# Performance work log

Hardware: AMD Instinct MI355X
Metric: run time of the kernel (lower is better)

The kernel has to match this reference:

```python
"""Two-layer hybrid decoder trunk with parallel head groups (Hymba-style) and adaLN conditioning.

Each layer:
  mixer sub-layer : h = RMSNorm(x)*(1+scale)+shift ; p = h @ W_in (one combined projection whose
                    columns are partitioned among three head groups)
                    A: chunked causal spatial gating unit (gMLP), 4 heads x 64
                    B: Griffin recurrent block (causal conv4 + RG-LRU), 6 blocks x 64
                    C: RWKV-7 time mixing (data-dependent decay, generalized delta-rule state), 6 heads x 64
                    y = concat(A,B,C) @ W_out ; x = x + gate * y
  channel sub-layer: h = RMSNorm(x)*(1+scale)+shift ; x = x + gate * ConvGLU-FFN(h)
Final RMSNorm.
Inputs : x (BATCH, SEQ, D_MODEL) f32, c (BATCH, D_MODEL) f32, per-layer weights stacked on a DEPTH axis.
Output : (BATCH, SEQ, D_MODEL).
"""
import jax, jax.numpy as jnp
from jax import lax

D_MODEL = 1024
BATCH = 8
SEQ = 4096
DEPTH = 2

HEAD_DIM = 64
D_A = D_MODEL // 4
D_B = 3 * D_MODEL // 8
D_C = 3 * D_MODEL // 8
D_MIX = D_A + D_B + D_C
N_HEADS_A = D_A // HEAD_DIM
N_BLOCKS_B = D_B // HEAD_DIM
N_HEADS_C = D_C // HEAD_DIM
CHUNK = 128
CONV_B = 4
LRU_C = 8.0
LORA_W = 64
LORA_A = 64
LORA_G = 128
D_FF = 2816
CONV_FF = 3
N_MOD = 6
EPS = 1e-6
LN_EPS = 1e-5
GN_EPS = 64e-5
P_A = 2 * D_A
P_B = 2 * D_B
P_C = 3 * D_C + LORA_W + LORA_A + LORA_G
P_IN = P_A + P_B + P_C


def rms_norm(x, g):
    xf = x.astype(jnp.float32)
    y = xf * lax.rsqrt(jnp.mean(xf * xf, axis=-1, keepdims=True) + EPS)
    return (y * g.astype(jnp.float32)).astype(x.dtype)


def causal_dwconv(x, w, b):
    k_w = w.shape[0]
    s = x.shape[1]
    xp = jnp.pad(x, ((0, 0), (k_w - 1, 0), (0, 0)))
    y = b + w[0] * xp[:, 0:s]
    for j in range(1, k_w):
        y = y + w[j] * xp[:, j:j + s]
    return y


def token_shift(x):
    return jnp.pad(x[:, :-1], ((0, 0), (1, 0), (0, 0)))


def chunked_sgu(p, ln_g, ln_b, w_s, b_s):
    z = jax.nn.gelu(p)
    u, v = jnp.split(z, 2, axis=-1)
    vf = v.astype(jnp.float32)
    mu = jnp.mean(vf, axis=-1, keepdims=True)
    var = jnp.mean(jnp.square(vf - mu), axis=-1, keepdims=True)
    v = ((vf - mu) * lax.rsqrt(var + LN_EPS) * ln_g.astype(jnp.float32) + ln_b.astype(jnp.float32)).astype(p.dtype)
    bn, s, _ = v.shape
    v = v.reshape(bn, s // CHUNK, CHUNK, N_HEADS_A, HEAD_DIM)
    mask = jnp.tril(jnp.ones((CHUNK, CHUNK), dtype=bool))
    w = jnp.where(mask, w_s, 0.0)
    mixed = jnp.einsum('hts,bnshd->bnthd', w, v) + b_s.T[None, None, :, :, None]
    return u * mixed.reshape(bn, s, D_A)


def rg_lru_block(p, conv_w, conv_b, w_ra, b_ra, w_ix, b_ix, lam):
    xr, yg = jnp.split(p, 2, axis=-1)
    xr = causal_dwconv(xr, conv_w, conv_b)
    bn, s, _ = xr.shape
    xh = xr.reshape(bn, s, N_BLOCKS_B, HEAD_DIM)
    r = jax.nn.sigmoid(jnp.einsum('bshi,hij->bshj', xh, w_ra).reshape(bn, s, D_B) + b_ra)
    i = jax.nn.sigmoid(jnp.einsum('bshi,hij->bshj', xh, w_ix).reshape(bn, s, D_B) + b_ix)
    log_a = (-LRU_C * r.astype(jnp.float32)) * jax.nn.softplus(-lam.astype(jnp.float32))
    a = jnp.exp(log_a)
    bterm = jnp.sqrt(-jnp.expm1(2.0 * log_a)) * (i * xr).astype(jnp.float32)

    def combine(left, right):
        a1, b1 = left
        a2, b2 = right
        return a1 * a2, a2 * b1 + b2

    _, h = lax.associative_scan(combine, (a, bterm), axis=1)
    return jax.nn.gelu(yg) * h.astype(p.dtype)


def rwkv7_time_mix(p, mu, w0, w2, a0, a2, g2, k_k, k_a, r_k, ln_w, ln_b):
    p = p + (token_shift(p) - p) * mu
    r, k, v, xw, xa, xg = jnp.split(
        p, [D_C, 2 * D_C, 3 * D_C, 3 * D_C + LORA_W, 3 * D_C + LORA_W + LORA_A], axis=-1)
    w = -jax.nn.softplus(-(w0 + jnp.tanh(xw) @ w2)) - 0.5
    decay = jnp.exp(-jnp.exp(w.astype(jnp.float32)))
    a = jax.nn.sigmoid(a0 + xa @ a2)
    g = jax.nn.sigmoid(xg) @ g2
    bn, s, _ = r.shape

    def heads(t):
        return t.astype(jnp.float32).reshape(bn, s, N_HEADS_C, HEAD_DIM)

    kk = heads(k * k_k)
    kk = kk * lax.rsqrt(jnp.maximum(jnp.sum(kk * kk, axis=-1, keepdims=True), 1e-24))
    k = k * (1.0 + (a - 1.0) * k_a)
    rh, kh, vh, wh, ah = heads(r), heads(k), heads(v), heads(decay), heads(a)

    def step(state, inp):
        r_t, w_t, k_t, v_t, kk_t, a_t = inp
        sa = jnp.einsum('bhvk,bhk->bhv', state, kk_t)
        state = (state * w_t[:, :, None, :]
                 - sa[..., :, None] * (kk_t * a_t)[..., None, :]
                 + v_t[..., :, None] * k_t[..., None, :])
        return state, jnp.einsum('bhvk,bhk->bhv', state, r_t)

    seq_first = [jnp.moveaxis(t, 1, 0) for t in (rh, wh, kh, vh, kk, ah)]
    state0 = jnp.zeros((bn, N_HEADS_C, HEAD_DIM, HEAD_DIM), jnp.float32)
    _, out = lax.scan(step, state0, tuple(seq_first))
    out = jnp.moveaxis(out, 0, 1)
    mean = jnp.mean(out, axis=-1, keepdims=True)
    var = jnp.mean(jnp.square(out - mean), axis=-1, keepdims=True)
    out = ((out - mean) * lax.rsqrt(var + GN_EPS) * ln_w.astype(jnp.float32).reshape(N_HEADS_C, HEAD_DIM)
           + ln_b.astype(jnp.float32).reshape(N_HEADS_C, HEAD_DIM))
    bonus = jnp.sum(rh * kh * r_k.astype(jnp.float32), axis=-1, keepdims=True) * vh
    out = (out + bonus).reshape(bn, s, D_C).astype(p.dtype)
    return out * g


def conv_glu_ffn(h, w_up, conv_w, conv_b, w_down):
    gate, val = jnp.split(h @ w_up, 2, axis=-1)
    gate = causal_dwconv(gate, conv_w, conv_b)
    return (jax.nn.silu(gate) * val) @ w_down


def setup_inputs(seed: int = 0) -> dict:
    key = jax.random.key(seed)
    ks = jax.random.split(key, 40)
    f32 = jnp.float32
    nrm = lambda k, shape, s: jax.random.normal(k, shape, f32) * s
    L = DEPTH
    u_a = jax.random.uniform(ks[15], (L, D_B), f32, 0.9, 0.999)
    s_a = u_a ** (1.0 / LRU_C)
    return {
        "x": nrm(ks[0], (BATCH, SEQ, D_MODEL), 1.0),
        "c": nrm(ks[1], (BATCH, D_MODEL), 1.0),
        "w_mod": nrm(ks[2], (L, D_MODEL, N_MOD * D_MODEL), 0.5 * D_MODEL ** -0.5),
        "b_mod": nrm(ks[3], (L, N_MOD * D_MODEL), 0.02),
        "norm_mix": 1.0 + nrm(ks[4], (L, D_MODEL), 0.02),
        "w_in": nrm(ks[5], (L, D_MODEL, P_IN), D_MODEL ** -0.5),
        "w_out": nrm(ks[6], (L, D_MIX, D_MODEL), D_MIX ** -0.5),
        "sgu_ln_g": 1.0 + nrm(ks[7], (L, D_A), 0.02),
        "sgu_ln_b": nrm(ks[8], (L, D_A), 0.02),
        "sgu_w": nrm(ks[9], (L, N_HEADS_A, CHUNK, CHUNK), 0.05),
        "sgu_b": 1.0 + nrm(ks[10], (L, N_HEADS_A, CHUNK), 0.02),
        "lru_conv_w": nrm(ks[11], (L, CONV_B, D_B), CONV_B ** -0.5),
        "lru_conv_b": nrm(ks[12], (L, D_B), 0.02),
        "lru_w_a": nrm(ks[13], (L, N_BLOCKS_B, HEAD_DIM, HEAD_DIM), HEAD_DIM ** -0.5),
        "lru_b_a": nrm(ks[14], (L, D_B), 0.02),
        "lru_w_x": nrm(ks[16], (L, N_BLOCKS_B, HEAD_DIM, HEAD_DIM), HEAD_DIM ** -0.5),
        "lru_b_x": nrm(ks[17], (L, D_B), 0.02),
        "lru_lambda": jnp.log(s_a) - jnp.log1p(-s_a),
        "rwkv_mu": jax.random.uniform(ks[18], (L, P_C), f32, 0.0, 1.0),
        "rwkv_w0": jax.random.uniform(ks[19], (L, D_C), f32, -6.0, -1.0),
        "rwkv_w2": nrm(ks[20], (L, LORA_W, D_C), 0.5 * LORA_W ** -0.5),
        "rwkv_a0": nrm(ks[21], (L, D_C), 0.1),
        "rwkv_a2": nrm(ks[22], (L, LORA_A, D_C), 0.5 * LORA_A ** -0.5),
        "rwkv_g2": nrm(ks[23], (L, LORA_G, D_C), LORA_G ** -0.5),
        "rwkv_k_k": 0.85 + nrm(ks[24], (L, D_C), 0.02),
        "rwkv_k_a": 1.0 + nrm(ks[25], (L, D_C), 0.02),
        "rwkv_r_k": nrm(ks[26], (L, N_HEADS_C, HEAD_DIM), 0.1),
        "rwkv_ln_w": 1.0 + nrm(ks[27], (L, D_C), 0.02),
        "rwkv_ln_b": nrm(ks[28], (L, D_C), 0.02),
        "norm_ffn": 1.0 + nrm(ks[29], (L, D_MODEL), 0.02),
        "ffn_w_up": nrm(ks[30], (L, D_MODEL, 2 * D_FF), D_MODEL ** -0.5),
        "ffn_conv_w": nrm(ks[31], (L, CONV_FF, D_FF), CONV_FF ** -0.5),
        "ffn_conv_b": nrm(ks[32], (L, D_FF), 0.02),
        "ffn_w_down": nrm(ks[33], (L, D_FF, D_MODEL), D_FF ** -0.5),
        "norm_final": 1.0 + nrm(ks[34], (D_MODEL,), 0.02),
    }


def reference(x, c, w_mod, b_mod, norm_mix, w_in, w_out,
              sgu_ln_g, sgu_ln_b, sgu_w, sgu_b,
              lru_conv_w, lru_conv_b, lru_w_a, lru_b_a, lru_w_x, lru_b_x, lru_lambda,
              rwkv_mu, rwkv_w0, rwkv_w2, rwkv_a0, rwkv_a2, rwkv_g2, rwkv_k_k, rwkv_k_a,
              rwkv_r_k, rwkv_ln_w, rwkv_ln_b,
              norm_ffn, ffn_w_up, ffn_conv_w, ffn_conv_b, ffn_w_down, norm_final):
    c_act = jax.nn.silu(c)
    for l in range(DEPTH):
        mod = c_act @ w_mod[l] + b_mod[l]
        sh1, sc1, gt1, sh2, sc2, gt2 = [m[:, None, :] for m in jnp.split(mod, N_MOD, axis=-1)]
        h = rms_norm(x, norm_mix[l]) * (1.0 + sc1) + sh1
        p = h @ w_in[l]
        p_a, p_b, p_c = jnp.split(p, [P_A, P_A + P_B], axis=-1)
        y_a = chunked_sgu(p_a, sgu_ln_g[l], sgu_ln_b[l], sgu_w[l], sgu_b[l])
        y_b = rg_lru_block(p_b, lru_conv_w[l], lru_conv_b[l], lru_w_a[l], lru_b_a[l],
                           lru_w_x[l], lru_b_x[l], lru_lambda[l])
        y_c = rwkv7_time_mix(p_c, rwkv_mu[l], rwkv_w0[l], rwkv_w2[l], rwkv_a0[l], rwkv_a2[l],
                             rwkv_g2[l], rwkv_k_k[l], rwkv_k_a[l], rwkv_r_k[l],
                             rwkv_ln_w[l], rwkv_ln_b[l])
        y = jnp.concatenate([y_a, y_b, y_c], axis=-1) @ w_out[l]
        x = x + gt1 * y
        h = rms_norm(x, norm_ffn[l]) * (1.0 + sc2) + sh2
        x = x + gt2 * conv_glu_ffn(h, ffn_w_up[l], ffn_conv_w[l], ffn_conv_b[l], ffn_w_down[l])
    return rms_norm(x, norm_final)
```

## Files before the change

### kernel.hip

```cpp
#include <hip/hip_runtime.h>
#include <hip/hip_cooperative_groups.h>
#include <cstdio>
#include <cstdint>
namespace pg8 {
#define PG8_LAS __attribute__((address_space(3)))
typedef unsigned short bf16_t;
typedef short bf16x8 __attribute__((ext_vector_type(8)));
typedef float f32x4 __attribute__((ext_vector_type(4)));
typedef unsigned u32x4 __attribute__((ext_vector_type(4)));
constexpr int BM = 256, BK = 64, HALF = 128, HTB = HALF * BK * 2  , STAGE_BYTES = 8 * HTB, NXCD = 8, WGM = 8;

__host__ __device__ __forceinline__ int lds_byte(int r, int c) { const int st = (r >> 4) * 2 + (c >> 5), rr = r & 15, cc = c & 31, ob = rr * 64 + cc * 2; return st * 1024 + (ob ^ (((ob >> 9) & 1) << 5)); }
__host__ __device__ __forceinline__ void stage_rc(int b, int& R, int& C) { const int st = b / 1024, sb = b % 1024, swz = sb ^ (((sb >> 9) & 1) << 5); R = (st >> 1) * 16 + swz / 64; C = (st & 1) * 32 + (swz % 64) / 2; }
__host__ __device__ __forceinline__ int perm32(int rho) { const int n = rho >> 4, i = rho & 15; return 8 * (i >> 2) + 4 * n + (i & 3); }

struct Unit { int pm, pn; };
struct Gemm { const bf16_t* A; const bf16_t* Bt; int M, N, K; };

struct StaticOrder {
    int nM, nN, nwg, G, c;
    __host__ __device__ void init(int M, int N, int G_, int c_) { nM = M / BM; nN = N / BM; nwg = nM * nN; G = G_; c = c_; }
    __host__ __device__ bool next(int i, Unit& u) const {
        const long L = (long)i * G + c; if (L >= nwg) return false;
        int wgid = (int)L; { const int q = nwg / NXCD, r = nwg % NXCD, xcd = wgid % NXCD, off = wgid / NXCD; wgid = (xcd < r ? xcd * (q + 1) : r * (q + 1) + (xcd - r) * q) + off; }
        const int nig = WGM * nN, gid = wgid / nig, fm = gid * WGM, gsz = (nM - fm) < WGM ? (nM - fm) : WGM;
        u.pm = fm + ((wgid % nig) % gsz); u.pn = (wgid % nig) / gsz; return true;
    }
    __device__ __forceinline__ void a_ready(const Unit&) const {}
    __device__ __forceinline__ void done(const Unit&) const {}
};

__device__ __forceinline__ unsigned cvt_pk_bf16(float lo, float hi) { unsigned r; asm volatile("v_cvt_pk_bf16_f32 %0, %1, %2" : "=v"(r) : "v"(lo), "v"(hi)); return r; }
typedef float f32x2 __attribute__((ext_vector_type(2)));
__device__ __forceinline__ f32x2 gelu_pk(f32x2 v) {
    const f32x2 av = __builtin_elementwise_abs(v), d = av * 0.2316418882f + 1.0f;
    f32x2 t; t.x = __builtin_amdgcn_rcpf(d.x); t.y = __builtin_amdgcn_rcpf(d.y);
    f32x2 q = t * 0.5307027145f + (-0.7265760135f); q = q * t + 0.7107068705f; q = q * t + (-0.142248368f); q = q * t + 0.127414796f; q = q * t;
    const f32x2 s = (v * v) * (-0.72134752044f);
    f32x2 e; e.x = __builtin_amdgcn_exp2f(s.x); e.y = __builtin_amdgcn_exp2f(s.y);
    const f32x2 m = v * (q * e), r = v - m;
    f32x2 o; o.x = v.x < 0.f ? m.x : r.x; o.y = v.y < 0.f ? m.y : r.y; return o;
}

template <int ACT  > struct EpiBf16 {
    static constexpr bool PERM = true, AFTER_DRAIN = false; static_assert(ACT == 0 || ACT == 1, "EpiBf16: ACT is 0 (none) or 1 (gelu_pk)");
    bf16_t* O; int ldc; const float* bias; int split_cols; size_t split_stride; float scale0;
    __device__ __forceinline__ void operator()(const f32x4 (&acc)[2][2][4][2], const Unit& u, int wr, int wc, int fr, int fq) const {
        const int row0 = u.pm * BM + wr * 64 + fr; int colt = u.pn * BM; bf16_t* base = O;
        float sc = 1.f; if (split_cols) { const int t = colt / split_cols; base += (size_t)t * split_stride; colt -= t * split_cols; if (t == 0) sc = scale0; }
        const int col0 = colt + wc * 32 + 8 * fq, bcol0 = u.pn * BM + wc * 32 + 8 * fq;
        f32x4 bv[2][2];
#pragma unroll
        for (int bj = 0; bj < 2; ++bj)
#pragma unroll
            for (int n = 0; n < 2; ++n) bv[bj][n] = bias ? *(const f32x4*)(bias + bcol0 + bj * HALF + 4 * n) : (f32x4){0.f, 0.f, 0.f, 0.f};
#pragma unroll
        for (int ai = 0; ai < 2; ++ai)
#pragma unroll
            for (int m = 0; m < 4; ++m) { bf16_t* rowp = base + (size_t)(row0 + ai * HALF + m * 16) * ldc + col0;
#pragma unroll
                for (int bj = 0; bj < 2; ++bj) { f32x4 v0 = acc[ai][bj][m][0] + bv[bj][0], v1 = acc[ai][bj][m][1] + bv[bj][1];
                    if (ACT == 1) { f32x2 a = gelu_pk((f32x2){v0[0], v0[1]}), b = gelu_pk((f32x2){v0[2], v0[3]}), c = gelu_pk((f32x2){v1[0], v1[1]}), d = gelu_pk((f32x2){v1[2], v1[3]});
                        v0 = (f32x4){a.x, a.y, b.x, b.y}; v1 = (f32x4){c.x, c.y, d.x, d.y}; }
                    v0 = v0 * sc; v1 = v1 * sc; u32x4 w; w.x = cvt_pk_bf16(v0[0], v0[1]); w.y = cvt_pk_bf16(v0[2], v0[3]); w.z = cvt_pk_bf16(v1[0], v1[1]); w.w = cvt_pk_bf16(v1[2], v1[3]);
                    *(u32x4*)(rowp + bj * HALF) = w; } }
    }
};

typedef unsigned u32x2v __attribute__((ext_vector_type(2)));

struct EpiRes {
    static constexpr bool PERM = false, AFTER_DRAIN = false;
    const float* base; float* out; int ldc; const float* gate; int gate_ld; int rows_per_batch;
    __device__ __forceinline__ void operator()(const f32x4 (&acc)[2][2][4][2], const Unit& u, int wr, int wc, int fr, int fq) const {
        const int row0 = u.pm * BM + wr * 64 + fr, col0 = u.pn * BM + wc * 32 + 4 * fq;
        const float* gp = gate + (size_t)((u.pm * BM) / rows_per_batch) * gate_ld + col0;
        f32x4 gv[2][2];
#pragma unroll
        for (int bj = 0; bj < 2; ++bj)
#pragma unroll
            for (int n = 0; n < 2; ++n) gv[bj][n] = *(const f32x4*)(gp + bj * HALF + n * 16);
        f32x4 pre[3][2][2];
#define ER_LOAD(slot, g_) do { const size_t off_ = (size_t)(row0 + ((g_) >> 2) * HALF + ((g_) & 3) * 16) * ldc + col0; _Pragma("unroll") for (int bj = 0; bj < 2; ++bj) _Pragma("unroll") for (int n = 0; n < 2; ++n) pre[slot][bj][n] = *(const f32x4*)(base + off_ + bj * HALF + n * 16); } while (0)
        ER_LOAD(0, 0); ER_LOAD(1, 1);
#pragma unroll
        for (int g = 0; g < 8; ++g) { const int ai = g >> 2, m = g & 3; const size_t off = (size_t)(row0 + ai * HALF + m * 16) * ldc + col0;
            if (g + 2 < 8) ER_LOAD((g + 2) % 3, g + 2);
#pragma unroll
            for (int bj = 0; bj < 2; ++bj)
#pragma unroll
                for (int n = 0; n < 2; ++n) *(f32x4*)(out + off + bj * HALF + n * 16) = pre[g % 3][bj][n] + gv[bj][n] * acc[ai][bj][m][n]; }
#undef ER_LOAD
    }
};
struct EpiGV {
    static constexpr bool PERM = true, AFTER_DRAIN = false;
    bf16_t* G; bf16_t* V; int ldc;
    __device__ __forceinline__ void operator()(const f32x4 (&acc)[2][2][4][2], const Unit& u, int wr, int wc, int fr, int fq) const {
        const int row0 = u.pm * BM + wr * 64 + fr, col0 = u.pn * HALF + wc * 32 + 8 * fq;
#pragma unroll
        for (int ai = 0; ai < 2; ++ai)
#pragma unroll
            for (int m = 0; m < 4; ++m) { const size_t off = (size_t)(row0 + ai * HALF + m * 16) * ldc + col0;
#pragma unroll
                for (int bj = 0; bj < 2; ++bj) { const f32x4 v0 = acc[ai][bj][m][0], v1 = acc[ai][bj][m][1];
                    u32x4 w; w.x = cvt_pk_bf16(v0[0], v0[1]); w.y = cvt_pk_bf16(v0[2], v0[3]); w.z = cvt_pk_bf16(v1[0], v1[1]); w.w = cvt_pk_bf16(v1[2], v1[3]);
                    *(u32x4*)((bj ? V : G) + off) = w; } }
    }
};

__device__ __forceinline__ float xrow16_sum(float x) {
    auto s = __builtin_amdgcn_permlane16_swap(__float_as_uint(x), __float_as_uint(x), false, false);
    x = __uint_as_float(s[0]) + __uint_as_float(s[1]);
    auto t = __builtin_amdgcn_permlane32_swap(__float_as_uint(x), __float_as_uint(x), false, false);
    return __uint_as_float(t[0]) + __uint_as_float(t[1]);
}
__device__ __forceinline__ void load_rstd8(const float* SS, int row0, int fq, float inv_n, float eps, float (&rstd)[8]) {
    f32x4 p[8];
#pragma unroll
    for (int g = 0; g < 8; ++g) p[g] = *(const f32x4*)(SS + (size_t)(row0 + (g >> 2) * HALF + (g & 3) * 16) * 16 + 4 * fq);
#pragma unroll
    for (int g = 0; g < 8; ++g) rstd[g] = __builtin_amdgcn_rsqf(xrow16_sum((p[g][0] + p[g][1]) + (p[g][2] + p[g][3])) * inv_n + eps);
}
struct EpiResNorm {
    static constexpr bool PERM = false, AFTER_DRAIN = false;
    const float* base; float* out; int ldc; const float* gate; int gate_ld; int rows_per_batch; bf16_t* XS; const float* gamma; const float* sc; float* SS;
    __device__ __forceinline__ void operator()(const f32x4 (&acc)[2][2][4][2], const Unit& u, int wr, int wc, int fr, int fq) const {
        const int row0 = u.pm * BM + wr * 64 + fr, col0 = u.pn * BM + wc * 32 + 4 * fq;
        const int b = (u.pm * BM) / rows_per_batch;
        const float* gp = gate + (size_t)b * gate_ld + col0; const float* sp = sc + (size_t)b * gate_ld + col0;
        f32x4 gv[2][2], gs[2][2];
#pragma unroll
        for (int bj = 0; bj < 2; ++bj)
#pragma unroll
            for (int n = 0; n < 2; ++n) { gv[bj][n] = *(const f32x4*)(gp + bj * HALF + n * 16); gs[bj][n] = *(const f32x4*)(gamma + col0 + bj * HALF + n * 16) * (*(const f32x4*)(sp + bj * HALF + n * 16) + 1.f); }
        f32x4 pre[3][2][2];
#define ER_LOAD(slot, g_) do { const size_t off_ = (size_t)(row0 + ((g_) >> 2) * HALF + ((g_) & 3) * 16) * ldc + col0; _Pragma("unroll") for (int bj = 0; bj < 2; ++bj) _Pragma("unroll") for (int n = 0; n < 2; ++n) pre[slot][bj][n] = *(const f32x4*)(base + off_ + bj * HALF + n * 16); } while (0)
        ER_LOAD(0, 0); ER_LOAD(1, 1);
#pragma unroll
        for (int g = 0; g < 8; ++g) { const int ai = g >> 2, m = g & 3; const size_t off = (size_t)(row0 + ai * HALF + m * 16) * ldc + col0;
            if (g + 2 < 8) ER_LOAD((g + 2) % 3, g + 2);
            float ssq = 0.f;
#pragma unroll
            for (int bj = 0; bj < 2; ++bj)
#pragma unroll
                for (int n = 0; n < 2; ++n) { const f32x4 o = pre[g % 3][bj][n] + gv[bj][n] * acc[ai][bj][m][n];
                    *(f32x4*)(out + off + bj * HALF + n * 16) = o;
                    const f32x4 xs = o * gs[bj][n]; u32x2v w; w.x = cvt_pk_bf16(xs[0], xs[1]); w.y = cvt_pk_bf16(xs[2], xs[3]);
                    *(u32x2v*)(XS + off + bj * HALF + n * 16) = w;
                    ssq += (o[0] * o[0] + o[1] * o[1]) + (o[2] * o[2] + o[3] * o[3]); }
            ssq = xrow16_sum(ssq);
            if (fq == 0) SS[(size_t)(row0 + ai * HALF + m * 16) * 16 + 4 * u.pn + wc] = ssq; }
#undef ER_LOAD
    }
};
struct EpiBf16N {
    static constexpr bool PERM = true, AFTER_DRAIN = false;
    bf16_t* O; int ldc; const float* SS; const float* SW; int sw_ld; int rows_per_batch;
    __device__ __forceinline__ void operator()(const f32x4 (&acc)[2][2][4][2], const Unit& u, int wr, int wc, int fr, int fq) const {
        const int row0 = u.pm * BM + wr * 64 + fr, col0 = u.pn * BM + wc * 32 + 8 * fq;
        float rstd[8]; load_rstd8(SS, row0, fq, 1.f / 1024.f, 1e-6f, rstd);
        const float* swp = SW + (size_t)((u.pm * BM) / rows_per_batch) * sw_ld + col0;
        f32x4 sw[2][2];
#pragma unroll
        for (int bj = 0; bj < 2; ++bj)
#pragma unroll
            for (int n = 0; n < 2; ++n) sw[bj][n] = *(const f32x4*)(swp + bj * HALF + 4 * n);
#pragma unroll
        for (int ai = 0; ai < 2; ++ai)
#pragma unroll
            for (int m = 0; m < 4; ++m) { bf16_t* rowp = O + (size_t)(row0 + ai * HALF + m * 16) * ldc + col0; const float rs = rstd[ai * 4 + m];
#pragma unroll
                for (int bj = 0; bj < 2; ++bj) { const f32x4 v0 = acc[ai][bj][m][0] * rs + sw[bj][0], v1 = acc[ai][bj][m][1] * rs + sw[bj][1];
                    u32x4 w; w.x = cvt_pk_bf16(v0[0], v0[1]); w.y = cvt_pk_bf16(v0[2], v0[3]); w.z = cvt_pk_bf16(v1[0], v1[1]); w.w = cvt_pk_bf16(v1[2], v1[3]);
                    *(u32x4*)(rowp + bj * HALF) = w; } }
    }
};

template <int CTRL> __device__ __forceinline__ float dpp_keep(float old, float src) {
    return __builtin_bit_cast(float, __builtin_amdgcn_update_dpp(__builtin_bit_cast(int, old), __builtin_bit_cast(int, src), CTRL, 0xf, 0xf, false)); }
template <int CTRL> __device__ __forceinline__ float dpp_mov(float src) { return __builtin_bit_cast(float, __builtin_amdgcn_mov_dpp(__builtin_bit_cast(int, src), CTRL, 0xf, 0xf, true)); }
struct EpiGLU {
    static constexpr bool PERM = true, AFTER_DRAIN = false;
    bf16_t* H; int ldc; const float* cw; const float* cb; float* TG; float* HG; float* HV; PG8_LAS float* tail;
    const float* SS; const float* SW; int sw_ld; int rows_per_batch;
    __device__ __forceinline__ void operator()(const f32x4 (&acc)[2][2][4][2], const Unit& u, int wr, int wc, int fr, int fq) const {
        asm volatile("" : "+v"(fr), "+v"(fq));
        const int row0 = u.pm * BM + wr * 64 + fr, cl = wc * 32 + 8 * fq, col0 = u.pn * HALF + cl;
        f32x4 (&ac)[2][2][4][2] = const_cast<f32x4 (&)[2][2][4][2]>(acc);
        { float rstd[8]; load_rstd8(SS, row0, fq, 1.f / 1024.f, 1e-6f, rstd);
          const float* swp = SW + (size_t)((u.pm * BM) / rows_per_batch) * sw_ld + u.pn * BM + cl;
#pragma unroll
          for (int bj = 0; bj < 2; ++bj)
#pragma unroll
              for (int n = 0; n < 2; ++n) { const f32x4 swv = *(const f32x4*)(swp + bj * HALF + 4 * n);
#pragma unroll
                  for (int ai = 0; ai < 2; ++ai)
#pragma unroll
                      for (int m = 0; m < 4; ++m) ac[ai][bj][m][n] = ac[ai][bj][m][n] * rstd[ai * 4 + m] + swv; } }
#define GN(ai_, m_, n_) (acc[ai_][0][m_][n_])
#define VN(ai_, m_, n_) (acc[ai_][1][m_][n_])
        if (fr >= 14) {
#pragma unroll
            for (int ai = 0; ai < 2; ++ai)
#pragma unroll
                for (int n = 0; n < 2; ++n) *(PG8_LAS f32x4*)(tail + ((ai * 2 + wr) * 2 + (fr - 14)) * 128 + cl + 4 * n) = GN(ai, 3, n);
            if (wr == 1) {
#pragma unroll
                for (int n = 0; n < 2; ++n) *(f32x4*)(TG + ((size_t)u.pm * 2 + (fr - 14)) * ldc + col0 + 4 * n) = GN(1, 3, n);
            }
        }
        if (wr == 0 && fr < 2) {
// ... 436 lines not shown

__device__ __forceinline__ void norm0_phase(Frame& F, const float* X, const float* gamma, const float* mod_l, int sc_idx, bf16* XS) {
    const int gw = F.vcu * NWAVES + F.wave, NGW = F.G * NWAVES, lane = opaque_tid() & 63;
    f32x4 g[4], nx[4];
#pragma unroll
    for (int j = 0; j < 4; ++j) g[j] = *(const f32x4*)(gamma + 4 * (lane + 64 * j));
    if (gw < M) {
#pragma unroll
        for (int j = 0; j < 4; ++j) nx[j] = ((const f32x4*)(X + (size_t)gw * DM) + lane)[64 * j];
    }
    for (int m = gw; m < M; m += NGW) {
        f32x4 v[4]; float s = 0.f;
#pragma unroll
        for (int j = 0; j < 4; ++j) { v[j] = nx[j]; s += (v[j][0] * v[j][0] + v[j][1] * v[j][1]) + (v[j][2] * v[j][2] + v[j][3] * v[j][3]); }
        if (m + NGW < M) {
#pragma unroll
            for (int j = 0; j < 4; ++j) nx[j] = ((const f32x4*)(X + (size_t)(m + NGW) * DM) + lane)[64 * j];
        }
        const float* mb = mod_l + (size_t)(m >> 12) * NMOD + sc_idx * DM;
        f32x4 sc[4];
#pragma unroll
        for (int j = 0; j < 4; ++j) sc[j] = *(const f32x4*)(mb + 4 * (lane + 64 * j));
        const float tot = wave_sum(s);
        u32x2* o8 = (u32x2*)(XS + (size_t)m * DM) + lane;
#pragma unroll
        for (int j = 0; j < 4; ++j) o8[64 * j] = pack4(v[j] * g[j] * (sc[j] + 1.f));
        if (lane < 4) *(f32x4*)(F.SS + (size_t)m * 16 + 4 * lane) = (f32x4){lane == 0 ? tot : 0.f, 0.f, 0.f, 0.f};
    }
}
__device__ __forceinline__ void sw_phase(Frame& F) {
    const int tid = opaque_tid(), lane = tid & 63;
    const int gw = F.vcu * NWAVES + F.wave, NGW = F.G * NWAVES;
    LAS float* shl = (LAS float*)F.lds;
    for (int i = tid; i < NL * 2 * NB * DM / 4; i += NWAVES * 64) { const int e = 4 * i, k = e & 1023, b = (e >> 10) & 7, wh = (e >> 13) & 1, l = e >> 14;
        *(LAS f32x4*)(shl + e) = *(const f32x4*)(F.MOD + (size_t)(l * NB + b) * NMOD + (wh ? 3 : 0) * DM + k); }
    __syncthreads();
    constexpr int NT = NL * (PINP + DUP);
    for (int t = gw; t < NT; t += NGW) {
        const int l = t / (PINP + DUP), r = t - l * (PINP + DUP), wh = r >= PINP ? 1 : 0, n = r - wh * PINP;
        const bf16* wrow = (wh ? F.WUP + ((size_t)l * DUP + n) * DM : F.WIN + ((size_t)l * PINP + n) * DM) + 16 * lane;
        const u32x4 wa = *(const u32x4*)(wrow), wb = *(const u32x4*)(wrow + 8);
        float w[16] = {bflo(wa.x), bfhi(wa.x), bflo(wa.y), bfhi(wa.y), bflo(wa.z), bfhi(wa.z), bflo(wa.w), bfhi(wa.w), bflo(wb.x), bfhi(wb.x), bflo(wb.y), bfhi(wb.y), bflo(wb.z), bfhi(wb.z), bflo(wb.w), bfhi(wb.w)};
        float res = 0.f;
#pragma unroll
        for (int b = 0; b < NB; ++b) { const LAS float* sp = shl + ((l * 2 + wh) * NB + b) * DM + 16 * lane; float a = 0.f;
#pragma unroll
            for (int j = 0; j < 4; ++j) { const f32x4 sv = *(const LAS f32x4*)(sp + 4 * j); a += (sv[0] * w[4 * j] + sv[1] * w[4 * j + 1]) + (sv[2] * w[4 * j + 2] + sv[3] * w[4 * j + 3]); }
            a = wave_sum(a); if (lane == b) res = a; }
        if (lane < NB) { float* dst = wh ? F.SW2 + ((size_t)(l * NB + lane)) * DUP + n : F.SW1 + ((size_t)(l * NB + lane)) * PINP + n; *dst = res; }
    }
    __syncthreads();
}

#define LDS_BAR() do { asm volatile("s_waitcnt lgkmcnt(0)" ::: "memory"); __builtin_amdgcn_s_barrier(); asm volatile("" ::: "memory"); } while (0)
template <int PARTS  >
__device__ __forceinline__ void mix_chunk(Frame& F, const int l, const int ch) {
    const int wave = F.wave;
    const int n = ch & 31; const size_t r0 = (size_t)ch * 128;
    const bf16* P = F.P; bf16* Y = F.HY;
    LAS unsigned char* lds = F.lds;
#ifndef MK_MIXDUP
#define MK_MIXDUP 0
#endif
    if (PARTS & 1) for (int mrep = 0; mrep <= ((MK_MIXDUP) & 1); ++mrep) {
        if (mrep) LDS_BAR();
        const int tid = opaque_tid(), lane = tid & 63, r = lane & 31, hh = lane >> 5;
        LAS bf16* VT = (LAS bf16*)lds;
        LAS f32x2* ST = (LAS f32x2*)(lds + 69632);
        const int t = tid & 127, q = __builtin_amdgcn_readfirstlane(tid >> 7);
        const bf16* src = P + (r0 + t) * PINP + 256 + 64 * q;
        float v[64]; float s = 0.f, ss = 0.f;
#pragma unroll
        for (int i = 0; i < 8; ++i) { const u32x4 w = *(const u32x4*)(src + 8 * i);
            const float e0 = fgelu(bflo(w.x)), e1 = fgelu(bfhi(w.x)), e2 = fgelu(bflo(w.y)), e3 = fgelu(bfhi(w.y)), e4 = fgelu(bflo(w.z)), e5 = fgelu(bfhi(w.z)), e6 = fgelu(bflo(w.w)), e7 = fgelu(bfhi(w.w));
            v[8 * i + 0] = e0; v[8 * i + 1] = e1; v[8 * i + 2] = e2; v[8 * i + 3] = e3; v[8 * i + 4] = e4; v[8 * i + 5] = e5; v[8 * i + 6] = e6; v[8 * i + 7] = e7;
            s += ((e0 + e1) + (e2 + e3)) + ((e4 + e5) + (e6 + e7)); ss += ((e0 * e0 + e1 * e1) + (e2 * e2 + e3 * e3)) + ((e4 * e4 + e5 * e5) + (e6 * e6 + e7 * e7)); }
        ST[q * 128 + t] = (f32x2){s, ss};
        LDS_BAR();
        const f32x2 a0 = ST[t], a1 = ST[128 + t], a2 = ST[256 + t], a3 = ST[384 + t];
        const float mean = ((a0.x + a1.x) + (a2.x + a3.x)) * (1.f / 256.f), ex2 = ((a0.y + a1.y) + (a2.y + a3.y)) * (1.f / 256.f);
        const float rstd = __builtin_amdgcn_rsqf(fmaxf(ex2 - mean * mean, 0.f) + 1e-5f);
        const float* lg = F.sgu_ln_g + l * DA + 64 * q; const float* lb = F.sgu_ln_b + l * DA + 64 * q;
#pragma unroll
        for (int i = 0; i < 64; ++i) VT[(64 * q + i) * 136 + t] = f2bf((v[i] - mean) * rstd * lg[i] + lb[i]);
        LDS_BAR();
        const int h = wave >> 1, dh = wave & 1;
        const bf16* Wg = F.SGUW + (size_t)(l * 4 + h) * 128 * 128;
        const LAS bf16* vrow = VT + (64 * h + 32 * dh + r) * 136 + 8 * hh;
#pragma unroll 1
        for (int tb = 0; tb < 4; ++tb) {
            f32x16 acc;
#pragma unroll
            for (int i = 0; i < 16; ++i) acc[i] = 0.f;
            const bf16* wrow = Wg + (size_t)(32 * tb + r) * 128 + 8 * hh;
#pragma unroll 2
            for (int ks = 0; ks < 2 * (tb + 1); ++ks) {
                const bf16x8 a = *(const LAS bf16x8*)(vrow + 16 * ks);
                const bf16x8 b = *(const bf16x8*)(wrow + 16 * ks);
                acc = __builtin_amdgcn_mfma_f32_32x32x16_bf16(a, b, acc, 0, 0, 0);
            }
            const int tt = 32 * tb + r; const size_t row = r0 + tt;
            const float bias = F.sgu_b[(l * 4 + h) * 128 + tt];
            u32x2 uq[4];
#pragma unroll
            for (int g = 0; g < 4; ++g) uq[g] = *(const u32x2*)(P + row * PINP + 64 * h + 32 * dh + 8 * g + 4 * hh);
#pragma unroll
// ... 183 lines not shown
    constexpr int BUFF = 5 * CS * 64 + CS * 16;
    constexpr int OPF = CS * 16 * 16;
    constexpr int NCK = SEQ / CS;
    LAS float* buf = (LAS float*)F.lds;
    LAS float* opart = buf + 2 * BUFF;
    const size_t base = (size_t)b * SEQ * DC + 64 * h;
    if (tid >= 256) {
        const int lt = tid - 256, st = lt >> 4, q = lt & 15, vst = lt >> 2, vq = lt & 3;
        const size_t go = base + (size_t)st * DC + 4 * q;
        const bf16* gKK = F.KK + go; const bf16* gBV = F.BV + go; const bf16* gK = F.K + go; const bf16* gR = F.R + go; const bf16* gW = F.LD + go;
        const bf16* gV = F.V + base + (size_t)vst * DC + 16 * qt + 4 * vq;
        const int fg = lt >> 6, frow = (lt >> 2) & 15, fqd = lt & 3;
        bf16* gO = F.O + base + 16 * qt + (size_t)(4 * fg + fqd) * DC + frow;
        const bool ldv = lt < CS * 4;
        u32x2 kk0, bv0, k0, r0, v0 = (u32x2){0u, 0u}, kk1, bv1, k1, r1, v1 = (u32x2){0u, 0u}, kk2, bv2, k2, r2, v2 = (u32x2){0u, 0u}, w0, w1, w2;
#define SC_LOAD(S, ck) do { const size_t _o = (size_t)(ck) * CS * DC; kk##S = *(const u32x2*)(gKK + _o); bv##S = *(const u32x2*)(gBV + _o); k##S = *(const u32x2*)(gK + _o); r##S = *(const u32x2*)(gR + _o); \
        w##S = *(const u32x2*)(gW + _o); if (ldv) v##S = *(const u32x2*)(gV + _o); } while (0)
#define SC_STORE(S, bb) do { LAS float* _b = (bb) + st * 64 + 4 * q; *(LAS f32x4*)(_b) = unpack4(kk##S); { const f32x4 ld_ = unpack4(w##S); *(LAS f32x4*)(_b + CS * 64) = (f32x4){fexp(ld_[0]), fexp(ld_[1]), fexp(ld_[2]), fexp(ld_[3])}; } *(LAS f32x4*)(_b + 2 * CS * 64) = unpack4(bv##S); \
        *(LAS f32x4*)(_b + 3 * CS * 64) = unpack4(k##S); *(LAS f32x4*)(_b + 4 * CS * 64) = unpack4(r##S); if (ldv) { const f32x4 vv_ = unpack4(v##S); LAS float* _v = (bb) + 5 * CS * 64 + (4 * vq) * CS + vst; _v[0] = vv_[0]; _v[CS] = vv_[1]; _v[2 * CS] = vv_[2]; _v[3 * CS] = vv_[3]; } } while (0)
#define SC_FLUSH(ckf) do { const LAS f32x4* pp = (const LAS f32x4*)(opart + ((ckf) & 1) * OPF + fg * 1024 + 64 * frow + 16 * fqd); \
        f32x4 sm = (pp[0] + pp[1]) + (pp[2] + pp[3]); \
        _Pragma("unroll") for (int e_ = 0; e_ < 4; ++e_) { float x_ = sm[e_]; x_ += dppf<0xB1>(x_); x_ += dppf<0x4E>(x_); sm[e_] = x_; } \
        gO[(size_t)(ckf) * CS * DC] = f2bf(fqd == 0 ? sm[0] : (fqd == 1 ? sm[1] : (fqd == 2 ? sm[2] : sm[3]))); } while (0)
#define SC_ITER(S, c) do { if ((c) > 0) SC_FLUSH((c) - 1); if ((c) + 1 < NCK) SC_STORE(S, buf + (((c) + 1) & 1) * BUFF); if ((c) + 4 < NCK) SC_LOAD(S, (c) + 4); SC_BAR(); } while (0)
        SC_LOAD(0, 0); SC_LOAD(1, 1); SC_LOAD(2, 2); SC_STORE(0, buf); SC_LOAD(0, 3);
        SC_BAR();
        for (int ck = 0; ck < NCK; ck += 3) {
            SC_ITER(1, ck);
            if (ck + 1 < NCK) SC_ITER(2, ck + 1);
            if (ck + 2 < NCK) SC_ITER(0, ck + 2);
        }
        SC_FLUSH(NCK - 1);
#undef SC_ITER
#undef SC_LOAD
#undef SC_STORE
#undef SC_FLUSH
    } else {
        const int gl = tid & 15, row = tid >> 4;
#define SC_READ(T, cbp, tt) do { T.kk = *(const LAS f32x4*)((cbp) + (tt) * 64 + 4 * gl); T.w = *(const LAS f32x4*)((cbp) + CS * 64 + (tt) * 64 + 4 * gl); T.bb = *(const LAS f32x4*)((cbp) + 2 * CS * 64 + (tt) * 64 + 4 * gl); \
        T.k = *(const LAS f32x4*)((cbp) + 3 * CS * 64 + (tt) * 64 + 4 * gl); T.r = *(const LAS f32x4*)((cbp) + 4 * CS * 64 + (tt) * 64 + 4 * gl); } while (0)
        struct StepIn { f32x4 kk, w, bb, k, r; };
        SC_BAR();
        f32x2 sA = (f32x2){0.f, 0.f}, sB = (f32x2){0.f, 0.f};
        for (int ck = 0; ck < NCK; ++ck) {
            const LAS float* cb = buf + (ck & 1) * BUFF; LAS float* op = opart + (ck & 1) * OPF;
            StepIn sin[3];
            f32x4 vr[4], oq;
#pragma unroll
            for (int j = 0; j < 4; ++j) vr[j] = *(const LAS f32x4*)(cb + 5 * CS * 64 + row * CS + 4 * j);
            SC_READ(sin[0], cb, 0); SC_READ(sin[1], cb, 1);
#pragma unroll
            for (int tt = 0; tt < CS; ++tt) {
                if (tt + 2 < CS) SC_READ(sin[(tt + 2) % 3], cb, tt + 2);
                __builtin_amdgcn_sched_barrier(0);
                const StepIn& cur = sin[tt % 3];
                const f32x2 kkA = (f32x2){cur.kk[0], cur.kk[1]}, kkB = (f32x2){cur.kk[2], cur.kk[3]};
                f32x2 d2 = sA * kkA; d2 = sB * kkB + d2;
                const float p = red16(d2[0] + d2[1]);
                const float vv = vr[tt >> 2][tt & 3];
                const f32x2 uA = (f32x2){cur.k[0], cur.k[1]} * vv, uB = (f32x2){cur.k[2], cur.k[3]} * vv;
                sA = sA * (f32x2){cur.w[0], cur.w[1]} + uA; sB = sB * (f32x2){cur.w[2], cur.w[3]} + uB;
                sA = sA - (f32x2){cur.bb[0], cur.bb[1]} * p; sB = sB - (f32x2){cur.bb[2], cur.bb[3]} * p;
                f32x2 o2 = sA * (f32x2){cur.r[0], cur.r[1]}; o2 = sB * (f32x2){cur.r[2], cur.r[3]} + o2;
                oq[tt & 3] = o2[0] + o2[1];
                if ((tt & 3) == 3) *(LAS f32x4*)(op + (tt >> 2) * 1024 + 4 * tid) = oq;
            }
            SC_BAR();
        }
#undef SC_READ
    }
#undef SC_BAR
}
__device__ __forceinline__ void lru_fin_chunk(Frame& F, const int ch) {
    const int tid = opaque_tid(); if (tid >= 384) return;
    const int q = tid % 96, rs = tid / 96, b = ch >> 5, n = ch & 31;
    f32x4 hin = (f32x4){0.f, 0.f, 0.f, 0.f};
    for (int j = 0; j < n; ++j) { const f32x4 a = *(const f32x4*)(F.LRUSA + (size_t)(b * 32 + j) * DB + 4 * q), hh = *(const f32x4*)(F.LRUSH + (size_t)(b * 32 + j) * DB + 4 * q); hin = a * hin + hh; }
    bf16* Y = F.HY;
    for (int t0 = rs; t0 < 128; t0 += 32) {
        u32x2 a1[8], a2[8];
#pragma unroll
        for (int i = 0; i < 8; ++i) { const size_t row = (size_t)ch * 128 + t0 + 4 * i; a1[i] = *(const u32x2*)(Y + row * DM + 256 + 4 * q); a2[i] = *(const u32x2*)(F.Q2 + row * DB + 4 * q); }
#pragma unroll
        for (int i = 0; i < 8; ++i) { const size_t row = (size_t)ch * 128 + t0 + 4 * i; *(u32x2*)(Y + row * DM + 256 + 4 * q) = pack4(unpack4(a1[i]) + unpack4(a2[i]) * hin); }
    }
}
__device__ __forceinline__ void rwkv_fin_phase(Frame& F, const int l) {
    const int gw = F.vcu * NWAVES + F.wave, NGW = F.G * NWAVES, lane = opaque_tid() & 63, sub = lane >> 4, q = lane & 15;
    bf16* Y = F.HY;
    struct FinIn { u32x2 ov, r, k, v, g; };
#define FIN_LOAD(T, idx_) do { const int m_ = (idx_) / 6, h_ = (idx_) - 6 * m_; const size_t o_ = (size_t)m_ * DC + 64 * h_ + 4 * q; T.ov = *(const u32x2*)(F.O + o_); T.r = *(const u32x2*)(F.R + o_); T.k = *(const u32x2*)(F.K + o_); \
        T.v = *(const u32x2*)(F.V + o_); T.g = *(const u32x2*)(Y + (size_t)m_ * DM + 640 + 64 * h_ + 4 * q); } while (0)
    FinIn fin[2];
    constexpr int NIT = (M * 6) / (256 * NWAVES * 4);
    const int idx0 = gw * 4 + sub, stride = NGW * 4;
    if (NGW * 4 * NIT != M * 6) return;
    FIN_LOAD(fin[0], idx0);
#pragma unroll 2
    for (int it = 0; it < NIT; ++it) {
        const int idx = idx0 + it * stride;
        if (it + 1 < NIT) { if (it & 1) FIN_LOAD(fin[0], idx + stride); else FIN_LOAD(fin[1], idx + stride); }
        const FinIn& T = (it & 1) ? fin[1] : fin[0];
        const int m = idx / 6, h = idx - 6 * m; const int n4 = 64 * h + 4 * q;
        const f32x4 ov = unpack4(T.ov);
        const float mean = red16((ov[0] + ov[1]) + (ov[2] + ov[3])) * (1.f / 64.f);
        const f32x4 d = ov - mean;
        const float var = red16((d[0] * d[0] + d[1] * d[1]) + (d[2] * d[2] + d[3] * d[3])) * (1.f / 64.f);
// ... 87 lines not shown
}
__global__ void __launch_bounds__(NWAVES * 64, 2) mk_fwd(Args args) {
    extern __shared__ __attribute__((aligned(16))) unsigned char lds_raw[];
    LAS unsigned char* const lds = (LAS unsigned char*)lds_raw;
    for (int u = threadIdx.x; u < (LDS_BYTES - LDSCTL_OFF) / 4; u += NWAVES * 64) ((LAS unsigned*)(lds + LDSCTL_OFF))[u] = 0u;
    __syncthreads();
#if MK_MODE == 2
    XcdBarrier bar = xcd_barrier_post((unsigned*)((gu32*)(args.ws + WS_CTL) + CW_BAR), (volatile LAS unsigned*)(lds + MISC_OFF) + 8);
#define GRID_BAR() xcd_barrier(bar)
#elif MK_MODE == 1
    cg::grid_group grid = cg::this_grid();
#define GRID_BAR() grid.sync()
#else
#define GRID_BAR() do { } while (0)
#endif
    const int lo = args.ph_lo, hi = args.ph_hi;
#define IN(k) (lo <= (k) && (k) < hi)
#ifndef MK_PHMASK
#define MK_PHMASK 0xFFF
#endif
#define EN(t) (((MK_PHMASK) >> (t)) & 1)
#ifndef MK_DUPMASK
#define MK_DUPMASK 0
#endif
#define REP2(t) (((MK_DUPMASK) >> (t)) & 1)
#define SEAM(k) do { if (IN(k) && IN((k) + 1)) GRID_BAR(); } while (0)
#define PH_BEGIN(t, k) if (EN(t) && IN(k)) { for (int rep = 0; rep <= REP2(t); ++rep) { if (rep) GRID_BAR(); Frame F; frame_init(F, lds); \
        const float* mod_l = F.MOD + (size_t)l * NB * NMOD; const float* Xin = (l == 0) ? F.x : F.out; (void)mod_l; (void)Xin;
#define PH_END(k) } } SEAM(k);

    { const int l = 0; PH_BEGIN(0, 0) p0_prologue(F); PH_END(0) }
    for (int l = 0; l < NL; ++l) {
        const int pb = 1 + 10 * l;
        if (l == 0) { PH_BEGIN(1, pb + 0) sw_phase(F); norm0_phase(F, F.x, F.norm_mix, mod_l, 1, F.HY); PH_END(pb + 0) }
        PH_BEGIN(2, pb + 1) pg8::Gemm g{F.HY, F.WIN + (size_t)l * PINP * DM, M, PINP, DM}; pg8::StaticOrder S; S.init(M, PINP, F.G, (int)blockIdx.x);
            pg8::EpiBf16N E{F.P, PINP, F.SS, F.SW1 + (size_t)l * NB * PINP, PINP, SEQ};
            pg8::gemm_phase<pg8::EpiBf16N, pg8::StaticOrder, true, true>(F.lds, g, S, E); PH_END(pb + 1)
        PH_BEGIN(3, pb + 2) for (int ch = F.vcu; ch < M / 128; ch += F.G) mix_chunk<4>(F, l, ch); PH_END(pb + 2)
        PH_BEGIN(4, pb + 3)
            if (F.G >= 256) { if (F.vcu < 192) rwkv_scan_item(F, F.vcu); else if (rep == 0) for (int ch = F.vcu - 192; ch < M / 128; ch += F.G - 192) mix_chunk<3>(F, l, ch); }
            else { for (int it = F.vcu; it < 192; it += F.G) { rwkv_scan_item(F, it); __syncthreads(); } if (rep == 0) for (int ch = F.vcu; ch < M / 128; ch += F.G) mix_chunk<3>(F, l, ch); }
        PH_END(pb + 3)
        PH_BEGIN(5, pb + 4) for (int ch = F.vcu; ch < M / 128; ch += F.G) lru_fin_chunk(F, ch); rwkv_fin_phase(F, l); PH_END(pb + 4)
        PH_BEGIN(6, pb + 5) pg8::Gemm g{F.HY, F.WOUT + (size_t)l * DM * DM, M, DM, DM}; pg8::StaticOrder S; S.init(M, DM, F.G, (int)blockIdx.x);
            pg8::EpiResNorm E{Xin, F.out, DM, mod_l + 2 * DM, NMOD, SEQ, F.P, F.norm_ffn + l * DM, mod_l + 4 * DM, F.SS};
            pg8::gemm_phase<pg8::EpiResNorm, pg8::StaticOrder, true, true>(F.lds, g, S, E); PH_END(pb + 5)
        PH_BEGIN(8, pb + 7) pg8::Gemm g{F.P, F.WUP + (size_t)l * DUP * DM, M, DUP, DM}; pg8::StaticOrder S; S.init(M, DUP, F.G, (int)blockIdx.x);
            pg8::EpiGLU E{F.UV, DFF, F.ffn_conv_w + (size_t)l * 3 * DFF, F.ffn_conv_b + (size_t)l * DFF, F.TG, F.HG, F.HV, (LAS float*)(F.lds + TAIL_OFF), F.SS, F.SW2 + (size_t)l * NB * DUP, DUP, SEQ};
            pg8::gemm_phase<pg8::EpiGLU, pg8::StaticOrder, true, true>(F.lds, g, S, E); PH_END(pb + 7)
        PH_BEGIN(9, pb + 8) ffn_fix_phase(F, l); PH_END(pb + 8)
        PH_BEGIN(10, pb + 9) pg8::Gemm g{F.UV, F.WDN + (size_t)l * DM * DFF, M, DM, DFF}; pg8::StaticOrder S; S.init(M, DM, F.G, (int)blockIdx.x);
            if (l + 1 < NL) { pg8::EpiResNorm E{F.out, F.out, DM, mod_l + 5 * DM, NMOD, SEQ, F.HY, F.norm_mix + (l + 1) * DM, mod_l + (size_t)NB * NMOD + 1 * DM, F.SS};
                pg8::gemm_phase<pg8::EpiResNorm, pg8::StaticOrder, true, true>(F.lds, g, S, E); }
            else { pg8::EpiRes E{F.out, F.out, DM, mod_l + 5 * DM, NMOD, SEQ};
                pg8::gemm_phase<pg8::EpiRes, pg8::StaticOrder, true, true>(F.lds, g, S, E); } PH_END(pb + 9)
    }
    { const int l = 0; PH_BEGIN(11, NPHASE - 1) final_norm_phase(F, F.out, F.norm_final); PH_END(NPHASE - 1) }
#undef IN
#undef SEAM
}

extern "C" void kernel_launch(void* const* d_in, const int* in_sizes, int n_in, void* d_out, int out_size, void* d_ws, size_t ws_size, hipStream_t stream) {
    static int grid = 0;
    if (grid == 0) {
        if (n_in != 35 || in_sizes[0] != M * DM || out_size != M * DM || ws_size < WS_END) { fprintf(stderr, "kernel_launch: unexpected shapes (n_in %d, in0 %d, out %d, ws %zu); nothing launched\n", n_in, n_in > 0 ? in_sizes[0] : -1, out_size, ws_size); grid = -1; return; }
        int dev = 0, cus = 0, per_cu = 0;
        if (hipGetDevice(&dev) != hipSuccess || hipDeviceGetAttribute(&cus, hipDeviceAttributeMultiprocessorCount, dev) != hipSuccess) { grid = -1; return; }
        if (hipFuncSetAttribute((const void*)mk_fwd, hipFuncAttributeMaxDynamicSharedMemorySize, LDS_BYTES) != hipSuccess) { fprintf(stderr, "kernel_launch: hipFuncSetAttribute failed\n"); grid = -1; return; }
        if (hipOccupancyMaxActiveBlocksPerMultiprocessor(&per_cu, (const void*)mk_fwd, NWAVES * 64, LDS_BYTES) != hipSuccess || per_cu < 1) { fprintf(stderr, "kernel_launch: occupancy query says %d blocks per CU\n", per_cu); per_cu = 1; }
        (void)hipGetLastError();
        grid = cus;
    }
    if (grid < 0) return;
    Args a{};
    for (int i = 0; i < 35; ++i) a.in[i] = (const float*)d_in[i];
    a.out = (float*)d_out; a.ws = (unsigned char*)d_ws;
#if MK_MODE == 0
    for (int ph = 0; ph < NPHASE; ++ph) { a.ph_lo = ph; a.ph_hi = ph + 1; hipLaunchKernelGGL(mk_fwd, dim3(grid), dim3(NWAVES * 64), LDS_BYTES, stream, a); }
#else
    (void)hipMemsetAsync((char*)d_ws + WS_CTL, 0, CTL_ZERO_BYTES, stream);
    a.ph_lo = 0; a.ph_hi = NPHASE;
#if MK_MODE == 1
    void* kargs[] = {&a};
    hipError_t e = hipLaunchCooperativeKernel((const void*)mk_fwd, dim3(grid), dim3(NWAVES * 64), kargs, LDS_BYTES, stream);
    if (e != hipSuccess) fprintf(stderr, "kernel_launch: cooperative launch failed: %s (grid %d)\n", hipGetErrorString(e), grid);
#else
    hipLaunchKernelGGL(mk_fwd, dim3(grid), dim3(NWAVES * 64), LDS_BYTES, stream, a);
#endif
#endif
}
```

Baseline: 3.062 ms.

## Fuse final RMSNorm statistics into last down-projection epilogue

The last layer's down-projection epilogue now computes the residual sum, writes the gamma-scaled value as bf16 into a scratch buffer, and records per-row sum-of-squares instead of writing the f32 residual. A new final phase then only applies the per-row rstd to that buffer, so the separate final-norm pass no longer has to reread the f32 activations. The residual epilogue prefetch depth drops from three slots to two, opaque asm barriers are added on the lane indices, and a scheduling barrier in the RWKV scan is removed. The final output now passes through bf16 before scaling, which lowers its precision.

```diff
diff --git a/kernel.hip b/kernel.hip
--- a/kernel.hip
+++ b/kernel.hip
@@ -73,6 +73,7 @@
     static constexpr bool PERM = false, AFTER_DRAIN = false;
     const float* base; float* out; int ldc; const float* gate; int gate_ld; int rows_per_batch;
     __device__ __forceinline__ void operator()(const f32x4 (&acc)[2][2][4][2], const Unit& u, int wr, int wc, int fr, int fq) const {
+        asm volatile("" : "+v"(fr), "+v"(fq));
         const int row0 = u.pm * BM + wr * 64 + fr, col0 = u.pn * BM + wc * 32 + 4 * fq;
         const float* gp = gate + (size_t)((u.pm * BM) / rows_per_batch) * gate_ld + col0;
         f32x4 gv[2][2];
@@ -126,6 +127,7 @@
     static constexpr bool PERM = false, AFTER_DRAIN = false;
     const float* base; float* out; int ldc; const float* gate; int gate_ld; int rows_per_batch; bf16_t* XS; const float* gamma; const float* sc; float* SS;
     __device__ __forceinline__ void operator()(const f32x4 (&acc)[2][2][4][2], const Unit& u, int wr, int wc, int fr, int fq) const {
+        asm volatile("" : "+v"(fr), "+v"(fq));
         const int row0 = u.pm * BM + wr * 64 + fr, col0 = u.pn * BM + wc * 32 + 4 * fq;
         const int b = (u.pm * BM) / rows_per_batch;
         const float* gp = gate + (size_t)b * gate_ld + col0; const float* sp = sc + (size_t)b * gate_ld + col0;
@@ -133,19 +135,19 @@
 #pragma unroll
         for (int bj = 0; bj < 2; ++bj)
 #pragma unroll
-            for (int n = 0; n < 2; ++n) { gv[bj][n] = *(const f32x4*)(gp + bj * HALF + n * 16); gs[bj][n] = *(const f32x4*)(gamma + col0 + bj * HALF + n * 16) * (*(const f32x4*)(sp + bj * HALF + n * 16) + 1.f); }
-        f32x4 pre[3][2][2];
+            for (int n = 0; n < 2; ++n) { gv[bj][n] = *(const f32x4*)(gp + bj * HALF + n * 16); gs[bj][n] = *(const f32x4*)(gamma + col0 + bj * HALF + n * 16); if (sc) gs[bj][n] = gs[bj][n] * (*(const f32x4*)(sp + bj * HALF + n * 16) + 1.f); }
+        f32x4 pre[2][2][2];
 #define ER_LOAD(slot, g_) do { const size_t off_ = (size_t)(row0 + ((g_) >> 2) * HALF + ((g_) & 3) * 16) * ldc + col0; _Pragma("unroll") for (int bj = 0; bj < 2; ++bj) _Pragma("unroll") for (int n = 0; n < 2; ++n) pre[slot][bj][n] = *(const f32x4*)(base + off_ + bj * HALF + n * 16); } while (0)
-        ER_LOAD(0, 0); ER_LOAD(1, 1);
+        ER_LOAD(0, 0);
 #pragma unroll
         for (int g = 0; g < 8; ++g) { const int ai = g >> 2, m = g & 3; const size_t off = (size_t)(row0 + ai * HALF + m * 16) * ldc + col0;
-            if (g + 2 < 8) ER_LOAD((g + 2) % 3, g + 2);
+            if (g + 1 < 8) ER_LOAD((g + 1) & 1, g + 1);
             float ssq = 0.f;
 #pragma unroll
             for (int bj = 0; bj < 2; ++bj)
 #pragma unroll
-                for (int n = 0; n < 2; ++n) { const f32x4 o = pre[g % 3][bj][n] + gv[bj][n] * acc[ai][bj][m][n];
-                    *(f32x4*)(out + off + bj * HALF + n * 16) = o;
+                for (int n = 0; n < 2; ++n) { const f32x4 o = pre[g & 1][bj][n] + gv[bj][n] * acc[ai][bj][m][n];
+                    if (out) *(f32x4*)(out + off + bj * HALF + n * 16) = o;
                     const f32x4 xs = o * gs[bj][n]; u32x2v w; w.x = cvt_pk_bf16(xs[0], xs[1]); w.y = cvt_pk_bf16(xs[2], xs[3]);
                     *(u32x2v*)(XS + off + bj * HALF + n * 16) = w;
                     ssq += (o[0] * o[0] + o[1] * o[1]) + (o[2] * o[2] + o[3] * o[3]); }
@@ -158,6 +160,7 @@
     static constexpr bool PERM = true, AFTER_DRAIN = false;
     bf16_t* O; int ldc; const float* SS; const float* SW; int sw_ld; int rows_per_batch;
     __device__ __forceinline__ void operator()(const f32x4 (&acc)[2][2][4][2], const Unit& u, int wr, int wc, int fr, int fq) const {
+        asm volatile("" : "+v"(fr), "+v"(fq));
         const int row0 = u.pm * BM + wr * 64 + fr, col0 = u.pn * BM + wc * 32 + 8 * fq;
         float rstd[8]; load_rstd8(SS, row0, fq, 1.f / 1024.f, 1e-6f, rstd);
         const float* swp = SW + (size_t)((u.pm * BM) / rows_per_batch) * sw_ld + col0;
@@ -700,6 +703,25 @@
     __syncthreads();
 }
 
+__device__ __forceinline__ void final_scale_phase(Frame& F, const bf16* XS, float* out) {
+    const int gw = F.vcu * NWAVES + F.wave, NGW = F.G * NWAVES, lane = opaque_tid() & 63;
+    u32x2 nx[4]; float nss = 0.f;
+#define FS_LOAD(m_) do { _Pragma("unroll") for (int j = 0; j < 4; ++j) nx[j] = ((const u32x2*)(XS + (size_t)(m_) * DM) + lane)[64 * j]; nss = F.SS[(size_t)(m_) * 16 + (lane & 15)]; } while (0)
+    if (gw < M) FS_LOAD(gw);
+    for (int m = gw; m < M; m += NGW) {
+        u32x2 v[4];
+#pragma unroll
+        for (int j = 0; j < 4; ++j) v[j] = nx[j];
+        const float ss = nss;
+        if (m + NGW < M) FS_LOAD(m + NGW);
+        const float rstd = __builtin_amdgcn_rsqf(red16(ss) * (1.f / DM) + 1e-6f);
+        f32x4* o = (f32x4*)(out + (size_t)m * DM) + lane;
+#pragma unroll
+        for (int j = 0; j < 4; ++j) o[64 * j] = unpack4(v[j]) * rstd;
+    }
+#undef FS_LOAD
+}
+
 #define LDS_BAR() do { asm volatile("s_waitcnt lgkmcnt(0)" ::: "memory"); __builtin_amdgcn_s_barrier(); asm volatile("" ::: "memory"); } while (0)
 template <int PARTS  >
 __device__ __forceinline__ void mix_chunk(Frame& F, const int l, const int ch) {
@@ -989,7 +1011,6 @@
 #pragma unroll
             for (int tt = 0; tt < CS; ++tt) {
                 if (tt + 2 < CS) SC_READ(sin[(tt + 2) % 3], cb, tt + 2);
-                __builtin_amdgcn_sched_barrier(0);
                 const StepIn& cur = sin[tt % 3];
                 const f32x2 kkA = (f32x2){cur.kk[0], cur.kk[1]}, kkB = (f32x2){cur.kk[2], cur.kk[3]};
                 f32x2 d2 = sA * kkA; d2 = sB * kkB + d2;
@@ -1183,10 +1204,10 @@
         PH_BEGIN(10, pb + 9) pg8::Gemm g{F.UV, F.WDN + (size_t)l * DM * DFF, M, DM, DFF}; pg8::StaticOrder S; S.init(M, DM, F.G, (int)blockIdx.x);
             if (l + 1 < NL) { pg8::EpiResNorm E{F.out, F.out, DM, mod_l + 5 * DM, NMOD, SEQ, F.HY, F.norm_mix + (l + 1) * DM, mod_l + (size_t)NB * NMOD + 1 * DM, F.SS};
                 pg8::gemm_phase<pg8::EpiResNorm, pg8::StaticOrder, true, true>(F.lds, g, S, E); }
-            else { pg8::EpiRes E{F.out, F.out, DM, mod_l + 5 * DM, NMOD, SEQ};
-                pg8::gemm_phase<pg8::EpiRes, pg8::StaticOrder, true, true>(F.lds, g, S, E); } PH_END(pb + 9)
-    }
-    { const int l = 0; PH_BEGIN(11, NPHASE - 1) final_norm_phase(F, F.out, F.norm_final); PH_END(NPHASE - 1) }
+            else { pg8::EpiResNorm E{F.out, nullptr, DM, mod_l + 5 * DM, NMOD, SEQ, F.HY, F.norm_final, nullptr, F.SS};
+                pg8::gemm_phase<pg8::EpiResNorm, pg8::StaticOrder, true, true>(F.lds, g, S, E); } PH_END(pb + 9)
+    }
+    { const int l = 0; PH_BEGIN(11, NPHASE - 1) final_scale_phase(F, F.HY, F.out); PH_END(NPHASE - 1) }
 #undef IN
 #undef SEAM
 }
```

After: 3.000 ms. -2.0%, faster.
